# Kernel tuning notes

Measured on AMD Instinct MI355X. Metric: run time of the kernel, lower is better.

Reference implementation:

```python
import math
import jax, jax.numpy as jnp
from jax import lax
import numpy as np

D_MODEL = 1024
BATCH = 8
SEQ = 4096
DEPTH = 2

PLE_DIM = 256
D_FF = 2816
RMS_EPS = 1e-6
N_NORMS = 8

A_GROUPS = 4
A_WIDTH = 256
A_GROUP_DIM = A_WIDTH // A_GROUPS
A_CHUNK = 128

B_GROUPS = 4
B_WIDTH = 256
B_GROUP_DIM = B_WIDTH // B_GROUPS
CONV_W = 4
LRU_C = 8.0

C_HEADS = 8
C_KV_GROUPS = 2
C_HPG = C_HEADS // C_KV_GROUPS
HEAD_DIM = 64
C_WIDTH = C_HEADS * HEAD_DIM
KV_W = C_KV_GROUPS * HEAD_DIM
CMP_LEN = 32
CMP_STRIDE = 16
CMP_HIDDEN = 128
SEL_LEN = 64
SEL_TOP = 16
WINDOW = 512
Q_BLOCK = 64
FORCE_SCORE = 1e4
NEG = -1e30

N_BUCKETS = 32
MAX_DISTANCE = 1024

D_MIX = A_WIDTH + B_WIDTH + C_WIDTH
IN_SPLITS = (A_WIDTH, A_WIDTH, B_WIDTH, B_WIDTH, C_WIDTH, KV_W, KV_W, KV_W, KV_W, KV_W, KV_W, C_HEADS, C_HEADS, C_HEADS)
N_IN = 2 * A_WIDTH + 2 * B_WIDTH + C_WIDTH + 6 * KV_W + 3 * C_HEADS


def rmsnorm(x, g):
    xf = x.astype(jnp.float32)
    y = xf * lax.rsqrt(jnp.mean(xf * xf, axis=-1, keepdims=True) + RMS_EPS)
    return (y * g.astype(jnp.float32)).astype(x.dtype)


def swiglu(x, wg, wu, wd):
    return (jax.nn.silu(x @ wg) * (x @ wu)) @ wd


def t5_bucket(dist):
    n = jnp.maximum(dist, 0)
    max_exact = N_BUCKETS // 2
    nf = jnp.maximum(n, max_exact).astype(jnp.float32)
    large = max_exact + (jnp.log(nf / max_exact) / math.log(MAX_DISTANCE / max_exact)
                         * (N_BUCKETS - max_exact)).astype(jnp.int32)
    large = jnp.minimum(large, N_BUCKETS - 1)
    return jnp.where(n < max_exact, n, large)


def spatial_gating(u, v, norm_g, w_s, b_s):
    bn, s, _ = u.shape
    nc = s // A_CHUNK
    v = rmsnorm(v, norm_g).reshape(bn, nc, A_CHUNK, A_GROUPS, A_GROUP_DIM)
    w = jnp.where(jnp.tril(jnp.ones((A_CHUNK, A_CHUNK), bool)), w_s, 0)
    mixed = jnp.einsum('gts,bcsgd->bctgd', w, v) + b_s.T[None, None, :, :, None]
    return u * mixed.reshape(bn, s, A_WIDTH)


def rg_lru_block(xb, gate, conv_w, conv_b, wa, ba, wx, bx, lam):
    bn, s, w = xb.shape
    xp = jnp.pad(xb, ((0, 0), (CONV_W - 1, 0), (0, 0)))
    xc = sum(xp[:, k:k + s] * conv_w[k] for k in range(CONV_W)) + conv_b
    xg = xc.reshape(bn, s, B_GROUPS, B_GROUP_DIM)
    r = jax.nn.sigmoid(jnp.einsum('bsgi,gij->bsgj', xg, wa).reshape(bn, s, w) + ba)
    i = jax.nn.sigmoid(jnp.einsum('bsgi,gij->bsgj', xg, wx).reshape(bn, s, w) + bx)
    log_a = -LRU_C * r.astype(jnp.float32) * jax.nn.softplus(-lam.astype(jnp.float32))
    a = jnp.exp(log_a)
    b_in = jnp.sqrt(-jnp.expm1(2.0 * log_a)) * (i * xc).astype(jnp.float32)

    def combine(left, right):
        a1, b1 = left
        a2, b2 = right
        return a1 * a2, a2 * b1 + b2

    _, hs = lax.associative_scan(combine, (a, b_in), axis=1)
    return hs.astype(xb.dtype) * jax.nn.gelu(gate)


def compress(k, pos, w1, b1, w2, b2):
    bn, s, g, d = k.shape
    n_cmp = (s - CMP_LEN) // CMP_STRIDE + 1
    idx = jnp.arange(n_cmp)[:, None] * CMP_STRIDE + jnp.arange(CMP_LEN)[None, :]
    blk = k[:, idx] + pos[None, None, :, None, :]
    blk = jnp.moveaxis(blk, 3, 2).reshape(bn, n_cmp, g, CMP_LEN * d)
    return jax.nn.gelu(blk @ w1 + b1) @ w2 + b2


def nsa(q, kc_raw, vc_raw, ks, vs, kw, vw, gc, gs, gw, rel_bias, cmp_pos, cmp_w1, cmp_b1, cmp_w2, cmp_b2):
    bn, s = q.shape[:2]
    G, R, D = C_KV_GROUPS, C_HPG, HEAD_DIM
    n_cmp = (s - CMP_LEN) // CMP_STRIDE + 1
    n_sel = s // SEL_LEN
    top = min(SEL_TOP, n_sel)
    nq = s // Q_BLOCK
    scale = HEAD_DIM ** -0.5

    kc = compress(kc_raw, cmp_pos[0], cmp_w1[0], cmp_b1[0], cmp_w2[0], cmp_b2[0])
    vc = compress(vc_raw, cmp_pos[1], cmp_w1[1], cmp_b1[1], cmp_w2[1], cmp_b2[1])
    cs = jnp.arange(n_cmp) * CMP_STRIDE
    cmp_end = cs + CMP_LEN - 1
    ss = jnp.arange(n_sel) * SEL_LEN
    overlap = jnp.clip(jnp.minimum(cs[:, None] + CMP_LEN, ss[None] + SEL_LEN)
                       - jnp.maximum(cs[:, None], ss[None]), 0, None).astype(jnp.float32) / CMP_LEN
    ks_blk = ks.reshape(bn, n_sel, SEL_LEN, G, D).transpose(0, 3, 1, 2, 4)
    vs_blk = vs.reshape(bn, n_sel, SEL_LEN, G, D).transpose(0, 3, 1, 2, 4)
    kw_pad = jnp.pad(kw, ((0, 0), (WINDOW, 0), (0, 0), (0, 0)))
    vw_pad = jnp.pad(vw, ((0, 0), (WINDOW, 0), (0, 0), (0, 0)))
    rb_heads = rel_bias.astype(jnp.float32).reshape(N_BUCKETS, G, R)
    rb_grp = rb_heads.transpose(1, 0, 2)
    bi = jnp.arange(bn)[:, None, None, None]
    gi = jnp.arange(G)[None, None, :, None]
    gi5 = jnp.arange(G)[None, None, :, None, None]
    j_sel = jnp.arange(n_sel)

    def block_fn(args):
        c, qc = args
        t = c * Q_BLOCK + jnp.arange(Q_BLOCK)
        d_c = t[:, None] - cmp_end[None]
        ok_c = d_c >= 0
        lg = (jnp.einsum('btgrd,bngd->bgrtn', qc, kc).astype(jnp.float32) * scale
              + rb_heads[t5_bucket(d_c)].transpose(2, 3, 0, 1))
        p_c = jax.nn.softmax(jnp.where(ok_c, lg, NEG), axis=-1) * ok_c
        o_c = jnp.einsum('bgrtn,bngd->btgrd', p_c.astype(vc.dtype), vc)
        imp = jnp.einsum('bgrtn,nj->btgj', p_c, overlap)
        blk_t = (t // SEL_LEN)[None, :, None, None]
        forced = (j_sel == 0) | (j_sel == blk_t) | (j_sel == blk_t - 1)
        score = jnp.where(j_sel <= blk_t, jnp.where(forced, FORCE_SCORE, imp), -1.0)
        top_v, top_i = lax.top_k(score, top)
        kg = ks_blk[bi, gi, top_i]
        vg = vs_blk[bi, gi, top_i]
        tok = top_i[..., None] * SEL_LEN + jnp.arange(SEL_LEN)
        d_s = t[None, :, None, None, None] - tok
        ok_s = (d_s >= 0) & (top_v >= 0.0)[..., None]
        bias_s = jnp.moveaxis(rb_grp[gi5, t5_bucket(d_s)], -1, 3)
        lg = jnp.einsum('btgrd,btgkld->btgrkl', qc, kg).astype(jnp.float32) * scale + bias_s
        lg = jnp.where(ok_s[:, :, :, None], lg, NEG)
        p_s = jax.nn.softmax(lg.reshape(bn, Q_BLOCK, G, R, top * SEL_LEN), axis=-1).reshape(lg.shape)
        o_s = jnp.einsum('btgrkl,btgkld->btgrd', p_s.astype(vg.dtype), vg)
        kwc = lax.dynamic_slice_in_dim(kw_pad, c * Q_BLOCK, Q_BLOCK + WINDOW, axis=1)
        vwc = lax.dynamic_slice_in_dim(vw_pad, c * Q_BLOCK, Q_BLOCK + WINDOW, axis=1)
        spos = c * Q_BLOCK - WINDOW + jnp.arange(Q_BLOCK + WINDOW)
        d_w = t[:, None] - spos[None]
        ok_w = (d_w >= 0) & (d_w < WINDOW) & (spos[None] >= 0)
        lg = (jnp.einsum('btgrd,bsgd->bgrts', qc, kwc).astype(jnp.float32) * scale
              + rb_heads[t5_bucket(d_w)].transpose(2, 3, 0, 1))
        p_w = jax.nn.softmax(jnp.where(ok_w, lg, NEG), axis=-1)
        o_w = jnp.einsum('bgrts,bsgd->btgrd', p_w.astype(vwc.dtype), vwc)
        return o_c, o_s, o_w

    q_blocks = jnp.moveaxis(q.reshape(bn, nq, Q_BLOCK, G, R, D), 1, 0)
    o_c, o_s, o_w = lax.map(block_fn, (jnp.arange(nq), q_blocks))

    def unblock(o):
        return jnp.moveaxis(o, 0, 1).reshape(bn, s, C_HEADS, D)

    out = (jax.nn.sigmoid(gc)[..., None] * unblock(o_c)
           + jax.nn.sigmoid(gs)[..., None] * unblock(o_s)
           + jax.nn.sigmoid(gw)[..., None] * unblock(o_w))
    return out.reshape(bn, s, C_WIDTH)


def setup_inputs(seed: int = 0) -> dict:
    key = jax.random.key(seed)
    ks = jax.random.split(key, 26)
    L = DEPTH

    def nrm(k, shape, scale):
        return jax.random.normal(k, shape, jnp.float32) * scale

    lam_u = jax.random.uniform(ks[17], (L, B_WIDTH), jnp.float32, 0.9, 0.999)
    lam_s = lam_u ** (1.0 / LRU_C)
    return {
        "x": nrm(ks[0], (BATCH, SEQ, D_MODEL), 1.0),
        "p": nrm(ks[1], (L, BATCH, SEQ, PLE_DIM), 1.0),
        "rel_bias": nrm(ks[2], (N_BUCKETS, C_HEADS), 0.2),
        "norm_g": 1.0 + nrm(ks[3], (L, N_NORMS, D_MODEL), 0.05),
        "ffn_w_gate": nrm(ks[4], (L, 2, D_MODEL, D_FF), D_MODEL ** -0.5),
        "ffn_w_up": nrm(ks[5], (L, 2, D_MODEL, D_FF), D_MODEL ** -0.5),
        "ffn_w_down": nrm(ks[6], (L, 2, D_FF, D_MODEL), D_FF ** -0.5),
        "w_in": nrm(ks[7], (L, D_MODEL, N_IN), D_MODEL ** -0.5),
        "w_out": nrm(ks[8], (L, D_MIX, D_MODEL), D_MIX ** -0.5),
        "sgu_norm_g": 1.0 + nrm(ks[9], (L, A_WIDTH), 0.05),
        "sgu_w": nrm(ks[10], (L, A_GROUPS, A_CHUNK, A_CHUNK), A_CHUNK ** -0.5),
        "sgu_b": 1.0 + nrm(ks[11], (L, A_GROUPS, A_CHUNK), 0.1),
        "conv_w": nrm(ks[12], (L, CONV_W, B_WIDTH), CONV_W ** -0.5),
        "conv_b": nrm(ks[13], (L, B_WIDTH), 0.01),
        "lru_wa": nrm(ks[14], (L, B_GROUPS, B_GROUP_DIM, B_GROUP_DIM), B_GROUP_DIM ** -0.5),
        "lru_ba": nrm(ks[15], (L, B_WIDTH), 0.01),
        "lru_wx": nrm(ks[16], (L, B_GROUPS, B_GROUP_DIM, B_GROUP_DIM), B_GROUP_DIM ** -0.5),
        "lru_bx": nrm(ks[18], (L, B_WIDTH), 0.01),
        "lru_lambda": jnp.log(lam_s) - jnp.log1p(-lam_s),
        "cmp_pos": nrm(ks[19], (L, 2, CMP_LEN, HEAD_DIM), 0.02),
        "cmp_w1": nrm(ks[20], (L, 2, CMP_LEN * HEAD_DIM, CMP_HIDDEN), (CMP_LEN * HEAD_DIM) ** -0.5),
        "cmp_b1": nrm(ks[21], (L, 2, CMP_HIDDEN), 0.01),
        "cmp_w2": nrm(ks[22], (L, 2, CMP_HIDDEN, HEAD_DIM), CMP_HIDDEN ** -0.5),
        "cmp_b2": nrm(ks[23], (L, 2, HEAD_DIM), 0.01),
        "ple_w_gate": nrm(ks[24], (L, D_MODEL, D_MODEL), D_MODEL ** -0.5),
        "ple_w_proj": nrm(ks[25], (L, PLE_DIM, D_MODEL), PLE_DIM ** -0.5),
    }


def reference(x, p, rel_bias, norm_g, ffn_w_gate, ffn_w_up, ffn_w_down, w_in, w_out,
              sgu_norm_g, sgu_w, sgu_b, conv_w, conv_b, lru_wa, lru_ba, lru_wx, lru_bx, lru_lambda,
              cmp_pos, cmp_w1, cmp_b1, cmp_w2, cmp_b2, ple_w_gate, ple_w_proj):
    bn, s, _ = x.shape
    split_points = np.cumsum(IN_SPLITS)[:-1].tolist()
    h = x
    for i in range(DEPTH):
        g = norm_g[i]
        f = swiglu(rmsnorm(h, g[0]), ffn_w_gate[i, 0], ffn_w_up[i, 0], ffn_w_down[i, 0])
        h = h + 0.5 * rmsnorm(f, g[1])
# ... rest of the reference not shown
```

## Files before the change

### kernel.hip

```cpp
#include <hip/hip_runtime.h>
#include <hip/hip_cooperative_groups.h>
#include <cstdint>
#include <cstdio>
namespace cg = cooperative_groups;

#ifndef MK_FUSED
#define MK_FUSED 1
#endif

typedef unsigned short bf16_t;
typedef short bf16x8 __attribute__((ext_vector_type(8)));
typedef short bf16x4 __attribute__((ext_vector_type(4)));
typedef float f32x4 __attribute__((ext_vector_type(4)));
typedef unsigned long long u64;
typedef unsigned u32x4 __attribute__((ext_vector_type(4)));
typedef unsigned u32x2 __attribute__((ext_vector_type(2)));

constexpr int M_TOK = 32768, DM = 1024, DFF = 2816, NGU = 5632, NIN = 2328, LDZ = 2560, SEQ = 4096;
constexpr int NPHASE = 27;
constexpr int ZC_AU = 0, ZC_AV = 256, ZC_BX = 512, ZC_BG = 768, ZC_Q = 1024, ZC_KC = 1536, ZC_VC = 1664, ZC_KS = 1792, ZC_VS = 1920,
              ZC_KW = 2048, ZC_VW = 2176, ZC_GC = 2304, ZC_GS = 2312, ZC_GW = 2320;

constexpr size_t SZ_WGU = (size_t)NGU * 1024 * 2, SZ_WD = (size_t)1024 * DFF * 2, SZ_WIN = (size_t)LDZ * 1024 * 2, SZ_SQ = (size_t)1024 * 1024 * 2,
                 SZ_WPP = (size_t)1024 * 256 * 2, SZ_CW1 = (size_t)128 * 2048 * 2;
// ... 64 lines not shown
      for (int ps = 0; ps < 4; ++ps) {
        const int i = ps * 16 + (tid >> 4), j = (tid & 15) * 4;
        v[u][ps] = make_float4(0.f, 0.f, 0.f, 0.f);
        if (active && n0 + j < N) v[u][ps] = *(const float4*)(src + (size_t)(k0 + i) * N + n0 + j);
      }
    }
#pragma unroll
    for (int u = 0; u < 3; ++u)
#pragma unroll
      for (int ps = 0; ps < 4; ++ps) {
        const int i = ps * 16 + (tid >> 4), j = (tid & 15) * 4;
        float* d = lds + u * 4160 + i * 65 + j; d[0] = v[u][ps].x; d[1] = v[u][ps].y; d[2] = v[u][ps].z; d[3] = v[u][ps].w;
      }
    __syncthreads();
#pragma unroll
    for (int u = 0; u < 3; ++u) {
      const int tile = t0 + hb * 3 + u, tk = tile / ntn, tn = tile - tk * ntn, k0 = tk * 64, n0 = tn * 64;
      const int j = tid >> 2, kq = tid & 3, n = n0 + j;
      if (tile < nt && n < N) {
        const float* l = lds + u * 4160;
        unsigned w[8];
#pragma unroll
        for (int q = 0; q < 8; ++q) w[q] = pk2(l[(kq * 16 + 2 * q) * 65 + j], l[(kq * 16 + 2 * q + 1) * 65 + j]);
        bf16_t* o = dst + (size_t)((n >> 4) * rs + (n & 15) + ro) * ldd + k0 + kq * 16;
        u32x4 w0, w1; w0.x = w[0]; w0.y = w[1]; w0.z = w[2]; w0.w = w[3]; w1.x = w[4]; w1.y = w[5]; w1.z = w[6]; w1.w = w[7];
        *(u32x4*)o = w0; *(u32x4*)(o + 8) = w1;
      }
    }
    __syncthreads();
  }
}

struct RowRegs { float4 h[4]; u32x2 f[4]; };
__device__ __forceinline__ void rn_load(RowRegs& R, const float* hin, const bf16_t* f, int row, int lane) {
#pragma unroll
  for (int i = 0; i < 4; ++i) R.h[i] = *(const float4*)(hin + (size_t)row * 1024 + i * 256 + lane * 4);
  if (f) {
#pragma unroll
    for (int i = 0; i < 4; ++i) R.f[i] = *(const u32x2*)(f + (size_t)row * 1024 + i * 256 + lane * 4);
  }
}
__device__ __forceinline__ void rn_proc(RowRegs& R, float* hout, bool has_f, float scale, const float* gpost, const float* gpre, bf16_t* a, int row, int lane) {
  if (has_f) {
    float fv[4][4]; float ss = 0.f;
#pragma unroll
    for (int i = 0; i < 4; ++i) {
      fv[i][0] = __uint_as_float(R.f[i].x << 16); fv[i][1] = __uint_as_float(R.f[i].x & 0xffff0000u);
      fv[i][2] = __uint_as_float(R.f[i].y << 16); fv[i][3] = __uint_as_float(R.f[i].y & 0xffff0000u);
      ss += fv[i][0] * fv[i][0] + fv[i][1] * fv[i][1] + fv[i][2] * fv[i][2] + fv[i][3] * fv[i][3];
    }
    ss = wave_sum(ss);
    const float r = rsqrtf(ss * (1.f / 1024.f) + 1e-6f) * scale;
#pragma unroll
    for (int i = 0; i < 4; ++i) { const float4 g = *(const float4*)(gpost + i * 256 + lane * 4);
      R.h[i].x += fv[i][0] * r * g.x; R.h[i].y += fv[i][1] * r * g.y; R.h[i].z += fv[i][2] * r * g.z; R.h[i].w += fv[i][3] * r * g.w; }
  }
  if (hout) {
#pragma unroll
    for (int i = 0; i < 4; ++i) *(float4*)(hout + (size_t)row * 1024 + i * 256 + lane * 4) = R.h[i];
  }
  if (a) {
    float ss = 0.f;
#pragma unroll
    for (int i = 0; i < 4; ++i) ss += R.h[i].x * R.h[i].x + R.h[i].y * R.h[i].y + R.h[i].z * R.h[i].z + R.h[i].w * R.h[i].w;
    ss = wave_sum(ss);
    const float r = rsqrtf(ss * (1.f / 1024.f) + 1e-6f);
#pragma unroll
    for (int i = 0; i < 4; ++i) { const float4 g = *(const float4*)(gpre + i * 256 + lane * 4);
      u32x2 o; o.x = pk2(R.h[i].x * r * g.x, R.h[i].y * r * g.y); o.y = pk2(R.h[i].z * r * g.z, R.h[i].w * r * g.w);
      *(u32x2*)(a + (size_t)row * 1024 + i * 256 + lane * 4) = o; }
  }
}
__device__ __forceinline__ void resnorm_phase(const float* hin, float* hout, const bf16_t* f, float scale, const float* gpost, const float* gpre, bf16_t* a) {
  const int tid = TIDX, lane = tid & 63, stride = gridDim.x * 8;
  int r0 = blockIdx.x * 8 + (tid >> 6), r1 = r0 + stride;
  RowRegs A, B;
  if (r0 < M_TOK) rn_load(A, hin, f, r0, lane);
  for (;;) {
    if (r0 >= M_TOK) break;
    if (r1 < M_TOK) rn_load(B, hin, f, r1, lane);
    rn_proc(A, hout, f != nullptr, scale, gpost, gpre, a, r0, lane);
    r0 += 2 * stride;
    if (r1 >= M_TOK) break;
    if (r0 < M_TOK) rn_load(A, hin, f, r0, lane);
    rn_proc(B, hout, f != nullptr, scale, gpost, gpre, a, r1, lane);
    r1 += 2 * stride;
  }
}

__device__ __forceinline__ void prep_phase(const Params& P, char* ldsc) {
  char* ws = P.ws;
  for (int l = 0; l < 2; ++l) {
    for (int j = 0; j < 2; ++j) {
      const int lj = l * 2 + j;
      bf16_t* wgu = (bf16_t*)(ws + OFF_WGU + lj * SZ_WGU);
      tr_cvt(P.ffn_wg + (size_t)lj * 1024 * DFF, DFF, 1024, wgu, 1024, 32, 0, ldsc);
      tr_cvt(P.ffn_wu + (size_t)lj * 1024 * DFF, DFF, 1024, wgu, 1024, 32, 16, ldsc);
      tr_cvt(P.ffn_wd + (size_t)lj * DFF * 1024, 1024, DFF, (bf16_t*)(ws + OFF_WD + lj * SZ_WD), DFF, 16, 0, ldsc);
      tr_cvt(P.cmp_w1 + (size_t)lj * 2048 * 128, 128, 2048, (bf16_t*)(ws + OFF_CW1 + lj * SZ_CW1), 2048, 16, 0, ldsc);
    }
    tr_cvt(P.w_in + (size_t)l * 1024 * NIN, NIN, 1024, (bf16_t*)(ws + OFF_WIN + l * SZ_WIN), 1024, 16, 0, ldsc);
    tr_cvt(P.w_out + (size_t)l * 1024 * 1024, 1024, 1024, (bf16_t*)(ws + OFF_WOUT + l * SZ_SQ), 1024, 16, 0, ldsc);
    tr_cvt(P.ple_wg + (size_t)l * 1024 * 1024, 1024, 1024, (bf16_t*)(ws + OFF_WPG + l * SZ_SQ), 1024, 16, 0, ldsc);
    tr_cvt(P.ple_wp + (size_t)l * 256 * 1024, 1024, 256, (bf16_t*)(ws + OFF_WPP + l * SZ_WPP), 256, 16, 0, ldsc);
    for (int g = 0; g < 4; ++g) {
      tr_cvt(P.lru_wa + (size_t)(l * 4 + g) * 4096, 64, 64, (bf16_t*)(ws + OFF_WAT) + (l * 4 + g) * 4096, 64, 16, 0, ldsc);
      tr_cvt(P.lru_wx + (size_t)(l * 4 + g) * 4096, 64, 64, (bf16_t*)(ws + OFF_WXT) + (l * 4 + g) * 4096, 64, 16, 0, ldsc);
    }
  }
  const int tid = TIDX, gtid = blockIdx.x * 512 + tid, gn = gridDim.x * 512;
  for (int i = gtid; i < 2 * (LDZ - NIN) * 1024 / 8; i += gn) {
    const int l = i / ((LDZ - NIN) * 128), r = i - l * ((LDZ - NIN) * 128);
    *(f32x4*)((bf16_t*)(ws + OFF_WIN + l * SZ_WIN) + (size_t)NIN * 1024 + (size_t)r * 8) = zero4();
  }
  for (int i = gtid; i < 2 * 4 * 128 * 128; i += gn) { const int t = (i >> 7) & 127, s2 = i & 127; ((bf16_t*)(ws + OFF_SGUW))[i] = (s2 <= t) ? f2bf(P.sgu_w[i]) : (bf16_t)0; }
  for (int i = gtid; i < 2 * M_TOK * 256 / 4; i += gn) { const float4 v = ((const float4*)P.p)[i]; uint2 o; o.x = pk2(v.x, v.y); o.y = pk2(v.z, v.w); ((uint2*)(ws + OFF_PBF))[i] = o; }
  {
    float* lds = (float*)(ldsc + HBLK * 65536);
    for (int u = blockIdx.x; u < 4; u += gridDim.x) {
      const int t2 = HTID, kq = t2 >> 5, jq = t2 & 31;
      const float* w1 = P.cmp_w1 + (size_t)u * 2048 * 128; const float* pos = P.cmp_pos + (size_t)u * 2048;
      float4 sacc = make_float4(0.f, 0.f, 0.f, 0.f);
      for (int k = kq * 256; k < kq * 256 + 256; ++k) { const float pv = pos[k]; const float4 w = *(const float4*)(w1 + (size_t)k * 128 + jq * 4); sacc.x += pv * w.x; sacc.y += pv * w.y; sacc.z += pv * w.z; sacc.w += pv * w.w; }
      __syncthreads();
      lds[kq * 128 + jq * 4 + 0] = sacc.x; lds[kq * 128 + jq * 4 + 1] = sacc.y; lds[kq * 128 + jq * 4 + 2] = sacc.z; lds[kq * 128 + jq * 4 + 3] = sacc.w;
      __syncthreads();
      if (t2 < 128) { float t = P.cmp_b1[u * 128 + t2]; for (int q = 0; q < 8; ++q) t += lds[q * 128 + t2]; ((float*)(ws + OFF_CB1))[u * 128 + t2] = t; }
      __syncthreads();
    }
  }
  resnorm_phase(P.x, nullptr, nullptr, 0.f, nullptr, P.norm_g, (bf16_t*)(ws + OFF_A));
}

constexpr int G8_HT = 128 * 64;
__device__ __forceinline__ int g8_lds_byte(int r, int c) { const int st = (r >> 4) * 2 + (c >> 5), rr = r & 15, cc = c & 31, ob = rr * 64 + cc * 2; return st * 1024 + (ob ^ (((ob >> 9) & 1) << 5)); }
__device__ __forceinline__ void g8_stage_rc(int b, int& R, int& C) { const int st = b / 1024, sb = b % 1024, swz = sb ^ (((sb >> 9) & 1) << 5); R = (st >> 1) * 16 + swz / 64; C = (st & 1) * 32 + (swz % 64) / 2; }

__device__ __forceinline__ void gemm_core(f32x4 (&acc)[2][2][4][2], const bf16_t* __restrict__ A, int lda, const bf16_t* __restrict__ Bt, int ldb, int K, char* ldsc) {
  bf16_t* shm = (bf16_t*)ldsc;
  const int tid = TIDX, wid = tid >> 6, lane = tid & 63, wr = wid >> 2, wc = wid & 3, fr = lane & 15, fq = lane >> 4;
  int sr0, sc0;
  g8_stage_rc(tid * 16, sr0, sc0);
  const bf16_t* gA0 = A + (size_t)sr0 * lda + sc0;
  const bf16_t* gB0 = Bt + (size_t)sr0 * ldb + sc0;
  const size_t a64 = (size_t)64 * lda, b64 = (size_t)64 * ldb;
  const int lane_off = (fr * 64 + fq * 16) ^ ((((fr * 64 + fq * 16) >> 9) & 1) << 5);
  const char* ldA = ldsc + wr * 8192 + lane_off;
  const char* ldB = ldsc + 65536 + wc * 4096 + lane_off;
#define SA(b, h) (shm + ((b) * 2 + (h)) * G8_HT)
#define SB(b, h) (shm + (4 + (b) * 2 + (h)) * G8_HT)
#define STAGE_A(P, h, kt) { const bf16_t* g_ = gA0 + (size_t)(h) * 2 * a64 + (kt) * 64; glds16(g_, (char*)(P) + tid * 16); glds16(g_ + a64, (char*)(P) + tid * 16 + 8192); }
#define STAGE_B(P, h, kt) { const bf16_t* g_ = gB0 + (size_t)(h) * 2 * b64 + (kt) * 64; glds16(g_, (char*)(P) + tid * 16); glds16(g_ + b64, (char*)(P) + tid * 16 + 8192); }
#define LDA(dst, b, h) _Pragma("unroll") for (int m = 0; m < 4; ++m) _Pragma("unroll") for (int k = 0; k < 2; ++k) \
    dst[m][k] = *reinterpret_cast<const bf16x8*>(ldA + ((b) * 2 + (h)) * 16384 + (m * 2 + k) * 1024)
#define LDB(dst, b, h) _Pragma("unroll") for (int n = 0; n < 2; ++n) _Pragma("unroll") for (int k = 0; k < 2; ++k) \
    dst[n][k] = *reinterpret_cast<const bf16x8*>(ldB + ((b) * 2 + (h)) * 16384 + (n * 2 + k) * 1024)
#define MMA(ai, bj, At_, Bt_) do { __builtin_amdgcn_s_setprio(1); \
    _Pragma("unroll") for (int m = 0; m < 4; ++m) _Pragma("unroll") for (int n = 0; n < 2; ++n) _Pragma("unroll") for (int k = 0; k < 2; ++k) \
      acc[ai][bj][m][n] = mfma16(Bt_[n][k], At_[m][k], acc[ai][bj][m][n]); \
    __builtin_amdgcn_s_setprio(0); } while (0)
#define WAIT_V(n) asm volatile("s_waitcnt vmcnt(" #n ")" ::: "memory")
#define WAIT_L(n) asm volatile("s_waitcnt lgkmcnt(" #n ")" ::: "memory")
#define BAR __builtin_amdgcn_s_barrier()
#define SCHED __builtin_amdgcn_sched_barrier(0)
  bf16x8 At[4][2], B0[2][2], B1[2][2];
  const int nt = K >> 6;
  STAGE_B(SB(0, 0), 0, 0); STAGE_A(SA(0, 0), 0, 0);
  STAGE_B(SB(0, 1), 1, 0); STAGE_A(SA(0, 1), 1, 0);
  if (wr == 1) BAR;
  WAIT_V(4); BAR;
  STAGE_B(SB(1, 0), 0, 1); STAGE_A(SA(1, 0), 0, 1); STAGE_B(SB(1, 1), 1, 1);
  WAIT_V(6); BAR;
#pragma nounroll
  for (int t = 0; t < nt - 2; t += 2) {
    LDB(B0, 0, 0); SCHED; LDA(At, 0, 0); STAGE_A(SA(1, 1), 1, t + 1);
    WAIT_L(8); BAR; WAIT_L(0); MMA(0, 0, At, B0); BAR; SCHED;
    LDB(B1, 0, 1); STAGE_B(SB(0, 0), 0, t + 2);
    BAR; WAIT_L(0); MMA(0, 1, At, B1); BAR;
    LDA(At, 0, 1); STAGE_A(SA(0, 0), 0, t + 2);
    BAR; WAIT_L(0); MMA(1, 0, At, B0); BAR; SCHED;
    STAGE_B(SB(0, 1), 1, t + 2);
    WAIT_V(6); BAR; MMA(1, 1, At, B1); BAR;
    LDB(B0, 1, 0); SCHED; LDA(At, 1, 0); STAGE_A(SA(0, 1), 1, t + 2);
    WAIT_L(8); BAR; WAIT_L(0); MMA(0, 0, At, B0); BAR; SCHED;
    LDB(B1, 1, 1); STAGE_B(SB(1, 0), 0, t + 3);
    BAR; WAIT_L(0); MMA(0, 1, At, B1); BAR;
    LDA(At, 1, 1); STAGE_A(SA(1, 0), 0, t + 3);
    BAR; WAIT_L(0); MMA(1, 0, At, B0); BAR; SCHED;
    STAGE_B(SB(1, 1), 1, t + 3);
    WAIT_V(6); BAR; MMA(1, 1, At, B1); BAR;
  }
  { LDB(B0, 0, 0); LDA(At, 0, 0); STAGE_A(SA(1, 1), 1, nt - 1);
    BAR; WAIT_L(0); MMA(0, 0, At, B0); BAR;
    LDB(B1, 0, 1); BAR; WAIT_L(0); MMA(0, 1, At, B1); BAR;
    LDA(At, 0, 1); WAIT_V(4); BAR; WAIT_L(0); MMA(1, 0, At, B0); MMA(1, 1, At, B1); BAR; }
  { LDB(B0, 1, 0); LDA(At, 1, 0); WAIT_V(2); BAR; WAIT_L(0); MMA(0, 0, At, B0); BAR;
    LDB(B1, 1, 1); WAIT_V(0); BAR; WAIT_L(0); MMA(0, 1, At, B1); BAR;
    LDA(At, 1, 1); BAR; WAIT_L(0); MMA(1, 0, At, B0); MMA(1, 1, At, B1); BAR; }
  if (wr == 0) BAR;
  BAR;
#undef SA
#undef SB
#undef STAGE_A
#undef STAGE_B
#undef LDA
#undef LDB
#undef MMA
#undef WAIT_V
#undef WAIT_L
#undef BAR
#undef SCHED
}

template <class F> __device__ __forceinline__ void gemm_sched(int TN, F&& f) {
  const int npc = (TN + 1) >> 1, npatch = 8 * npc, xcd = blockIdx.x & 7, slot = blockIdx.x >> 3, nslot = gridDim.x >> 3;
  for (int pid = xcd; pid < npatch; pid += 8) {
    const int pr = pid / npc, pc = pid - pr * npc;
    for (int s = slot; s < 32; s += nslot) {
      const int tm = pr * 16 + (s & 15), tn = pc * 2 + (s >> 4);
      if (tn < TN) f(tm, tn);
    }
  }
}

#define GEMM_LANE const int tid_ = TIDX, lane_ = tid_ & 63, wid_ = tid_ >> 6, wr = wid_ >> 2, wc = wid_ & 3, fr = lane_ & 15, fq = lane_ >> 4
#define GEMM_EPI_LOOP _Pragma("unroll") for (int ai = 0; ai < 2; ++ai) _Pragma("unroll") for (int m = 0; m < 4; ++m) _Pragma("unroll") for (int bj = 0; bj < 2; ++bj)

__device__ __forceinline__ void gemm_up_phase(const bf16_t* a, const bf16_t* wgu, bf16_t* act, char* lds) {
  gemm_sched(NGU / 256, [&](int tm, int tn) {
    f32x4 acc[2][2][4][2];
    _Pragma("unroll") for (int i0 = 0; i0 < 2; ++i0) _Pragma("unroll") for (int i1 = 0; i1 < 2; ++i1) _Pragma("unroll") for (int i2 = 0; i2 < 4; ++i2) _Pragma("unroll") for (int i3 = 0; i3 < 2; ++i3) acc[i0][i1][i2][i3] = zero4();
    gemm_core(acc, a + (size_t)tm * 256 * 1024, 1024, wgu + (size_t)tn * 256 * 1024, 1024, 1024, lds);
    GEMM_LANE;
    GEMM_EPI_LOOP {
      const int row = tm * 256 + ai * 128 + wr * 64 + m * 16 + fr;
      const int col = tn * 128 + bj * 64 + wc * 16 + 4 * fq;
      const f32x4 g = acc[ai][bj][m][0], u = acc[ai][bj][m][1];
      uint2 o; o.x = pk2(silu_f(g[0]) * u[0], silu_f(g[1]) * u[1]); o.y = pk2(silu_f(g[2]) * u[2], silu_f(g[3]) * u[3]);
      *(uint2*)(act + (size_t)row * DFF + col) = o;
    }
  });
}

__device__ __forceinline__ void gemm_f32_phase(const bf16_t* A, int lda, const bf16_t* Bt, int K, float* out, char* lds) {
  gemm_sched(4, [&](int tm, int tn) {
    f32x4 acc[2][2][4][2];
    _Pragma("unroll") for (int i0 = 0; i0 < 2; ++i0) _Pragma("unroll") for (int i1 = 0; i1 < 2; ++i1) _Pragma("unroll") for (int i2 = 0; i2 < 4; ++i2) _Pragma("unroll") for (int i3 = 0; i3 < 2; ++i3) acc[i0][i1][i2][i3] = zero4();
    gemm_core(acc, A + (size_t)tm * 256 * lda, lda, Bt + (size_t)tn * 256 * K, K, K, lds);
    GEMM_LANE;
    GEMM_EPI_LOOP {
      const int row = tm * 256 + ai * 128 + wr * 64 + m * 16 + fr;
#pragma unroll
      for (int n = 0; n < 2; ++n) *(f32x4*)(out + (size_t)row * 1024 + tn * 256 + bj * 128 + wc * 32 + n * 16 + 4 * fq) = acc[ai][bj][m][n];
    }
  });
}

__device__ __forceinline__ void gemm_bf16_phase(const bf16_t* A, int lda, const bf16_t* Bt, int K, int TN, bf16_t* out, int ldo, char* lds) {
  gemm_sched(TN, [&](int tm, int tn) {
    f32x4 acc[2][2][4][2];
    _Pragma("unroll") for (int i0 = 0; i0 < 2; ++i0) _Pragma("unroll") for (int i1 = 0; i1 < 2; ++i1) _Pragma("unroll") for (int i2 = 0; i2 < 4; ++i2) _Pragma("unroll") for (int i3 = 0; i3 < 2; ++i3) acc[i0][i1][i2][i3] = zero4();
    gemm_core(acc, A + (size_t)tm * 256 * lda, lda, Bt + (size_t)tn * 256 * K, K, K, lds);
    GEMM_LANE;
    GEMM_EPI_LOOP {
      const int row = tm * 256 + ai * 128 + wr * 64 + m * 16 + fr;
#pragma unroll
      for (int n = 0; n < 2; ++n) {
        uint2 o; o.x = pk2(acc[ai][bj][m][n][0], acc[ai][bj][m][n][1]); o.y = pk2(acc[ai][bj][m][n][2], acc[ai][bj][m][n][3]);
        *(uint2*)(out + (size_t)row * ldo + tn * 256 + bj * 128 + wc * 32 + n * 16 + 4 * fq) = o;
      }
    }
  });
}

__device__ __forceinline__ void gemm_ple_phase(const bf16_t* a, const bf16_t* wpg, const bf16_t* pp, bf16_t* out, char* lds) {
  gemm_sched(4, [&](int tm, int tn) {
    f32x4 acc[2][2][4][2];
    _Pragma("unroll") for (int i0 = 0; i0 < 2; ++i0) _Pragma("unroll") for (int i1 = 0; i1 < 2; ++i1) _Pragma("unroll") for (int i2 = 0; i2 < 4; ++i2) _Pragma("unroll") for (int i3 = 0; i3 < 2; ++i3) acc[i0][i1][i2][i3] = zero4();
    gemm_core(acc, a + (size_t)tm * 256 * 1024, 1024, wpg + (size_t)tn * 256 * 1024, 1024, 1024, lds);
    GEMM_LANE;
    GEMM_EPI_LOOP {
      const int row = tm * 256 + ai * 128 + wr * 64 + m * 16 + fr;
#pragma unroll
      for (int n = 0; n < 2; ++n) {
        const int col = tn * 256 + bj * 128 + wc * 32 + n * 16 + 4 * fq;
        const u32x2 pv = *(const u32x2*)(pp + (size_t)row * 1024 + col);
        const f32x4 av = acc[ai][bj][m][n];
        u32x2 o;
        o.x = pk2(sigm(av[0]) * __uint_as_float(pv.x << 16), sigm(av[1]) * __uint_as_float(pv.x & 0xffff0000u));
        o.y = pk2(sigm(av[2]) * __uint_as_float(pv.y << 16), sigm(av[3]) * __uint_as_float(pv.y & 0xffff0000u));
        *(u32x2*)(out + (size_t)row * 1024 + col) = o;
      }
    }
  });
}

__device__ __forceinline__ void mixA_item(const Params& P, int layer, int idx, const bf16_t* z, bf16_t* y, char* lds) {
  const int g = idx & 3, bc = idx >> 2, tok0 = bc * 128;
  const int tid = HTID, lane = tid & 63, w = tid >> 6, fr = lane & 15, fq = lane >> 4;
  bf16_t* vT = (bf16_t*)lds;
  const float* ng = P.sgu_ng + layer * 256;
  {
    const int s = tid >> 1, half = tid & 1;
    const bf16_t* zr = z + (size_t)(tok0 + s) * LDZ + ZC_AV;
    float ss = 0.f;
#pragma unroll 4
    for (int i = 0; i < 16; ++i) { float v[8]; unpack8(*(const u32x4*)(zr + half * 128 + i * 8), v);
#pragma unroll
      for (int e = 0; e < 8; ++e) { const float t = gelu_t(v[e]); ss += t * t; } }
    ss += __shfl_xor(ss, 1);
    const float rs = rsqrtf(ss * (1.f / 256.f) + 1e-6f);
#pragma unroll
// ... 417 lines not shown
    NSA_RESET();
    int zg;
    if (br == 0) {
      nsa_branch<2>(0, 0, U, z + tokb * LDZ + ZC_KS + g * 64, z + tokb * LDZ + ZC_VS + g * 64, LDZ, t, hp * 2, mymask, Qf, O, m, l, inv, impw, lds);
      zg = ZC_GS;
    } else {
      const int kt0 = c > 8 ? c - 8 : 0;
      nsa_branch<3>(kt0, c - kt0 + 1, 0ull, z + tokb * LDZ + ZC_KW + g * 64, z + tokb * LDZ + ZC_VW + g * 64, LDZ, t, hp * 2, 0ull, Qf, O, m, l, inv, impw, lds);
      zg = ZC_GW;
    }
#pragma unroll
    for (int r = 0; r < 2; ++r) {
      float lt = l[r]; lt += __shfl_xor(lt, 16); lt += __shfl_xor(lt, 32);
      const float gt = sigm(bf2f(zq[zg + hb + r])) * (lt > 0.f ? 1.f / lt : 0.f);
#pragma unroll
      for (int df = 0; df < 4; ++df) {
        bf16_t* yp = yo + r * 64 + df * 16;
        const u32x2 pr = *(const u32x2*)yp;
        u32x2 o; o.x = pk2(__uint_as_float(pr.x << 16) + O[df][r][0] * gt, __uint_as_float(pr.x & 0xffff0000u) + O[df][r][1] * gt);
        o.y = pk2(__uint_as_float(pr.y << 16) + O[df][r][2] * gt, __uint_as_float(pr.y & 0xffff0000u) + O[df][r][3] * gt);
        *(u32x2*)yp = o;
      }
    }
  }
  __syncthreads();
}

__device__ __forceinline__ void run_phase(const Params& P, int ph, char* lds) {
  char* ws = P.ws;
  asm volatile("" : "+s"(ws));
  bf16_t* abuf = (bf16_t*)(ws + OFF_A);
  bf16_t* big = (bf16_t*)(ws + OFF_BIG);
  bf16_t* fbuf = (bf16_t*)(ws + OFF_F);
  float* hsl = (float*)(ws + OFF_F); float* Pc = hsl + (size_t)M_TOK * 256;
  bf16_t* kcv = (bf16_t*)(ws + OFF_KC);
  float* carryP = (float*)(ws + OFF_CARRY); float* carryH = carryP + 8 * 4 * 64 * 64;
  if (ph == 0) { prep_phase(P, lds); return; }
  const int layer = (ph - 1) / 13, sp = (ph - 1) % 13;
  const float* ng = P.norm_g + (size_t)layer * 8 * 1024;
#ifdef ONLY_SP
  if (sp != ONLY_SP) return;
#endif
  switch (sp) {
    case 0: case 8: {
      const int lj = layer * 2 + (sp == 8);
      gemm_up_phase(abuf, (const bf16_t*)(ws + OFF_WGU + lj * SZ_WGU), big, lds);
    } break;
    case 1: case 9: {
      const int lj = layer * 2 + (sp == 9);
      gemm_bf16_phase(big, DFF, (const bf16_t*)(ws + OFF_WD + lj * SZ_WD), DFF, 4, fbuf, 1024, lds);
    } break;
    case 2: resnorm_phase(layer == 0 ? P.x : P.out, P.out, fbuf, 0.5f, ng + 1 * 1024, ng + 2 * 1024, abuf); break;
    case 3: gemm_bf16_phase(abuf, 1024, (const bf16_t*)(ws + OFF_WIN + layer * SZ_WIN), 1024, LDZ / 256, big, LDZ, lds); break;
    case 4: {
      const int hb = HBLK; char* hl = lds + hb * 65536;
      for (int it = blockIdx.x * 2 + hb; it < 512; it += gridDim.x * 2) compress_item(P, layer, it, big, kcv, hl);
      for (int it = blockIdx.x * 2 + hb; it < 1024; it += gridDim.x * 2) mixA_item(P, layer, it, big, abuf, hl);
      for (int it = blockIdx.x * 2 + hb; it < 2048; it += gridDim.x * 2) mixB1_item(P, layer, it, big, hsl, Pc, carryP, carryH, hl);
    } break;
    case 5: {
      nsa_tables(P, blockIdx.x & 1, lds);
      for (int it = blockIdx.x; it < 1024; it += gridDim.x) {
        const int rnd = it / 256, pos = it % 256;
        const int c = (rnd & 1) ? (rnd >> 1) * 16 + (pos >> 4) : 63 - (rnd >> 1) * 16 - (pos >> 4);
        const int bg = pos & 15;
        nsa_item(P, bg >> 1, bg & 1, c, big, kcv, abuf, lds);
      }
      const int hb = HBLK;
      for (int it = blockIdx.x * 2 + hb; it < 2048; it += gridDim.x * 2) mixB2_item(it, big, hsl, Pc, carryP, carryH, abuf);
    } break;
    case 6: gemm_bf16_phase(abuf, 1024, (const bf16_t*)(ws + OFF_WOUT + layer * SZ_SQ), 1024, 4, fbuf, 1024, lds); break;
    case 7: resnorm_phase(P.out, P.out, fbuf, 1.0f, ng + 3 * 1024, ng + 4 * 1024, abuf); break;
    case 10:
      gemm_bf16_phase((const bf16_t*)(ws + OFF_PBF) + (size_t)layer * M_TOK * 256, 256, (const bf16_t*)(ws + OFF_WPP + layer * SZ_WPP), 256, 4, big, 1024, lds);
      resnorm_phase(P.out, P.out, fbuf, 0.5f, ng + 5 * 1024, ng + 6 * 1024, abuf);
      break;
    case 11: gemm_ple_phase(abuf, (const bf16_t*)(ws + OFF_WPG + layer * SZ_SQ), big, fbuf, lds); break;
    case 12: resnorm_phase(P.out, P.out, fbuf, 1.0f, ng + 7 * 1024, layer == 0 ? P.norm_g + 8 * 1024 : nullptr, layer == 0 ? abuf : nullptr); break;
  }
}

#define XB_TMO      128
#define XB_XCNT(j)  (256  + 64 * (j))
#define XB_XSUB(j)  (1280 + 64 * (j))
#define XB_XGEN(j)  (2304 + 64 * (j))
#define XB_TOP      3328
#define XB_TOPGEN   3392
#define XCD_BAR_WORDS 3456
#define XB_SPIN_CAP (1u << 20)
#define LAS __attribute__((address_space(3)))
__device__ __forceinline__ unsigned xb_ld(unsigned* p)              { return __hip_atomic_load(p, __ATOMIC_RELAXED, __HIP_MEMORY_SCOPE_AGENT); }
__device__ __forceinline__ unsigned xb_add(unsigned* p, unsigned v) { return __hip_atomic_fetch_add(p, v, __ATOMIC_RELAXED, __HIP_MEMORY_SCOPE_AGENT); }
__device__ __forceinline__ unsigned xb_xcc_id() { return (unsigned)__builtin_amdgcn_s_getreg((3 << 11) | 20) & 0xFu; }
#define XB_SPIN(cond, bar) do { unsigned _sp = 0; while (cond) { __builtin_amdgcn_s_sleep(1); \
    if ((++_sp & 255u) == 0u) { if (xb_ld(&(bar)[XB_TMO])) break; if (_sp > XB_SPIN_CAP) { atomicAdd(&(bar)[XB_TMO], 1u); break; } } } } while (0)
struct XcdBarrier { unsigned* bar; unsigned x; volatile LAS unsigned* st; };
__device__ __forceinline__ XcdBarrier xcd_barrier_post(unsigned* bar, volatile LAS unsigned* st) {
    XcdBarrier b; b.bar = bar; b.x = xb_xcc_id(); b.st = st;
    if (threadIdx.x == 0) (void)xb_add(&bar[XB_XCNT(b.x)], 1u);
    return b;
}
__device__ __forceinline__ void xcd_barrier_complete(unsigned* bar, unsigned x, unsigned& nloc, unsigned& nx) {
    const unsigned G = gridDim.x * gridDim.y * gridDim.z;
    unsigned sum, cnt, mine, sp = 0u;
    for (;;) {
        sum = 0u; cnt = 0u; mine = 0u;
#pragma unroll
        for (unsigned j = 0; j < 16; ++j) { const unsigned c = xb_ld(&bar[XB_XCNT(j)]); sum += c; cnt += (c > 0u) ? 1u : 0u; mine = (j == x) ? c : mine; }
        if (sum == G) break;
        __builtin_amdgcn_s_sleep(1);
        if ((++sp & 255u) == 0u) { if (xb_ld(&bar[XB_TMO])) break; if (sp > XB_SPIN_CAP) { atomicAdd(&bar[XB_TMO], 1u); break; } }
// ... 79 lines not shown
```

Measured before the change: 5.503 ms.

## Store residual stream in bf16 and prefetch next GEMM tile across epilogue

The residual stream h now lives in a bf16 workspace buffer instead of the fp32 output, written as fp32 only in the last resnorm phase. This halves residual read and write traffic in every resnorm phase. Separately, the GEMM tile scheduler becomes an iterator so the first global-to-LDS stages of the next tile are issued before the current tile's epilogue, overlapping load latency with epilogue stores. The bf16 residual adds rounding error that accumulates across layers and may affect accuracy.

Result: no change. 5.470 ms (-0.6%).

```diff
diff --git a/kernel.hip b/kernel.hip
--- a/kernel.hip
+++ b/kernel.hip
@@ -120,15 +120,21 @@
 }
 
 struct RowRegs { float4 h[4]; u32x2 f[4]; };
-__device__ __forceinline__ void rn_load(RowRegs& R, const float* hin, const bf16_t* f, int row, int lane) {
-#pragma unroll
-  for (int i = 0; i < 4; ++i) R.h[i] = *(const float4*)(hin + (size_t)row * 1024 + i * 256 + lane * 4);
+__device__ __forceinline__ void rn_load(RowRegs& R, const float* hin32, const bf16_t* hin16, const bf16_t* f, int row, int lane) {
+  if (hin32) {
+#pragma unroll
+    for (int i = 0; i < 4; ++i) R.h[i] = *(const float4*)(hin32 + (size_t)row * 1024 + i * 256 + lane * 4);
+  } else {
+#pragma unroll
+    for (int i = 0; i < 4; ++i) { const u32x2 v = *(const u32x2*)(hin16 + (size_t)row * 1024 + i * 256 + lane * 4);
+      R.h[i].x = __uint_as_float(v.x << 16); R.h[i].y = __uint_as_float(v.x & 0xffff0000u); R.h[i].z = __uint_as_float(v.y << 16); R.h[i].w = __uint_as_float(v.y & 0xffff0000u); }
+  }
   if (f) {
 #pragma unroll
     for (int i = 0; i < 4; ++i) R.f[i] = *(const u32x2*)(f + (size_t)row * 1024 + i * 256 + lane * 4);
   }
 }
-__device__ __forceinline__ void rn_proc(RowRegs& R, float* hout, bool has_f, float scale, const float* gpost, const float* gpre, bf16_t* a, int row, int lane) {
+__device__ __forceinline__ void rn_proc(RowRegs& R, float* hout32, bf16_t* hout16, bool has_f, float scale, const float* gpost, const float* gpre, bf16_t* a, int row, int lane) {
   if (has_f) {
     float fv[4][4]; float ss = 0.f;
 #pragma unroll
@@ -143,9 +149,13 @@
     for (int i = 0; i < 4; ++i) { const float4 g = *(const float4*)(gpost + i * 256 + lane * 4);
       R.h[i].x += fv[i][0] * r * g.x; R.h[i].y += fv[i][1] * r * g.y; R.h[i].z += fv[i][2] * r * g.z; R.h[i].w += fv[i][3] * r * g.w; }
   }
-  if (hout) {
-#pragma unroll
-    for (int i = 0; i < 4; ++i) *(float4*)(hout + (size_t)row * 1024 + i * 256 + lane * 4) = R.h[i];
+  if (hout32) {
+#pragma unroll
+    for (int i = 0; i < 4; ++i) *(float4*)(hout32 + (size_t)row * 1024 + i * 256 + lane * 4) = R.h[i];
+  }
+  if (hout16) {
+#pragma unroll
+    for (int i = 0; i < 4; ++i) { u32x2 o; o.x = pk2(R.h[i].x, R.h[i].y); o.y = pk2(R.h[i].z, R.h[i].w); *(u32x2*)(hout16 + (size_t)row * 1024 + i * 256 + lane * 4) = o; }
   }
   if (a) {
     float ss = 0.f;
@@ -159,19 +169,19 @@
       *(u32x2*)(a + (size_t)row * 1024 + i * 256 + lane * 4) = o; }
   }
 }
-__device__ __forceinline__ void resnorm_phase(const float* hin, float* hout, const bf16_t* f, float scale, const float* gpost, const float* gpre, bf16_t* a) {
+__device__ __forceinline__ void resnorm_phase(const float* hin32, const bf16_t* hin16, float* hout32, bf16_t* hout16, const bf16_t* f, float scale, const float* gpost, const float* gpre, bf16_t* a) {
   const int tid = TIDX, lane = tid & 63, stride = gridDim.x * 8;
   int r0 = blockIdx.x * 8 + (tid >> 6), r1 = r0 + stride;
   RowRegs A, B;
-  if (r0 < M_TOK) rn_load(A, hin, f, r0, lane);
+  if (r0 < M_TOK) rn_load(A, hin32, hin16, f, r0, lane);
   for (;;) {
     if (r0 >= M_TOK) break;
-    if (r1 < M_TOK) rn_load(B, hin, f, r1, lane);
-    rn_proc(A, hout, f != nullptr, scale, gpost, gpre, a, r0, lane);
+    if (r1 < M_TOK) rn_load(B, hin32, hin16, f, r1, lane);
+    rn_proc(A, hout32, hout16, f != nullptr, scale, gpost, gpre, a, r0, lane);
     r0 += 2 * stride;
     if (r1 >= M_TOK) break;
-    if (r0 < M_TOK) rn_load(A, hin, f, r0, lane);
-    rn_proc(B, hout, f != nullptr, scale, gpost, gpre, a, r1, lane);
+    if (r0 < M_TOK) rn_load(A, hin32, hin16, f, r0, lane);
+    rn_proc(B, hout32, hout16, f != nullptr, scale, gpost, gpre, a, r1, lane);
     r1 += 2 * stride;
   }
 }
@@ -217,13 +227,14 @@
       __syncthreads();
     }
   }
-  resnorm_phase(P.x, nullptr, nullptr, 0.f, nullptr, P.norm_g, (bf16_t*)(ws + OFF_A));
+  resnorm_phase(P.x, nullptr, nullptr, nullptr, nullptr, 0.f, nullptr, P.norm_g, (bf16_t*)(ws + OFF_A));
 }
 
 constexpr int G8_HT = 128 * 64;
 __device__ __forceinline__ int g8_lds_byte(int r, int c) { const int st = (r >> 4) * 2 + (c >> 5), rr = r & 15, cc = c & 31, ob = rr * 64 + cc * 2; return st * 1024 + (ob ^ (((ob >> 9) & 1) << 5)); }
 __device__ __forceinline__ void g8_stage_rc(int b, int& R, int& C) { const int st = b / 1024, sb = b % 1024, swz = sb ^ (((sb >> 9) & 1) << 5); R = (st >> 1) * 16 + swz / 64; C = (st & 1) * 32 + (swz % 64) / 2; }
 
+template <bool ISSUE_ONLY, bool PRE_ISSUED>
 __device__ __forceinline__ void gemm_core(f32x4 (&acc)[2][2][4][2], const bf16_t* __restrict__ A, int lda, const bf16_t* __restrict__ Bt, int ldb, int K, char* ldsc) {
   bf16_t* shm = (bf16_t*)ldsc;
   const int tid = TIDX, wid = tid >> 6, lane = tid & 63, wr = wid >> 2, wc = wid & 3, fr = lane & 15, fq = lane >> 4;
@@ -253,10 +264,14 @@
 #define SCHED __builtin_amdgcn_sched_barrier(0)
   bf16x8 At[4][2], B0[2][2], B1[2][2];
   const int nt = K >> 6;
-  STAGE_B(SB(0, 0), 0, 0); STAGE_A(SA(0, 0), 0, 0);
-  STAGE_B(SB(0, 1), 1, 0); STAGE_A(SA(0, 1), 1, 0);
+  if (!PRE_ISSUED) {
+    STAGE_B(SB(0, 0), 0, 0); STAGE_A(SA(0, 0), 0, 0);
+    STAGE_B(SB(0, 1), 1, 0); STAGE_A(SA(0, 1), 1, 0);
+  }
+  if (ISSUE_ONLY) return;
   if (wr == 1) BAR;
-  WAIT_V(4); BAR;
+  if (PRE_ISSUED) { WAIT_V(0); } else { WAIT_V(4); }
+  BAR;
   STAGE_B(SB(1, 0), 0, 1); STAGE_A(SA(1, 0), 0, 1); STAGE_B(SB(1, 1), 1, 1);
   WAIT_V(6); BAR;
 #pragma nounroll
@@ -300,72 +315,76 @@
 #undef SCHED
 }
 
-template <class F> __device__ __forceinline__ void gemm_sched(int TN, F&& f) {
-  const int npc = (TN + 1) >> 1, npatch = 8 * npc, xcd = blockIdx.x & 7, slot = blockIdx.x >> 3, nslot = gridDim.x >> 3;
-  for (int pid = xcd; pid < npatch; pid += 8) {
-    const int pr = pid / npc, pc = pid - pr * npc;
-    for (int s = slot; s < 32; s += nslot) {
-      const int tm = pr * 16 + (s & 15), tn = pc * 2 + (s >> 4);
-      if (tn < TN) f(tm, tn);
-    }
-  }
-}
+struct TileIt {
+  int TN, npc, npatch, slot, nslot, pid, s, tm, tn;
+  __device__ __forceinline__ void init(int TN_) { TN = TN_; npc = (TN + 1) >> 1; npatch = 8 * npc; slot = blockIdx.x >> 3; nslot = gridDim.x >> 3; pid = blockIdx.x & 7; s = slot - nslot; }
+  __device__ __forceinline__ bool next() {
+    for (;;) {
+      s += nslot;
+      if (s >= 32) { s = slot; pid += 8; }
+      if (pid >= npatch) return false;
+      const int pr = pid / npc, pc = pid - pr * npc;
+      tm = pr * 16 + (s & 15); tn = pc * 2 + (s >> 4);
+      if (tn < TN) return true;
+    }
+  }
+};
 
 #define GEMM_LANE const int tid_ = TIDX, lane_ = tid_ & 63, wid_ = tid_ >> 6, wr = wid_ >> 2, wc = wid_ & 3, fr = lane_ & 15, fq = lane_ >> 4
 #define GEMM_EPI_LOOP _Pragma("unroll") for (int ai = 0; ai < 2; ++ai) _Pragma("unroll") for (int m = 0; m < 4; ++m) _Pragma("unroll") for (int bj = 0; bj < 2; ++bj)
 
+template <class Epi> __device__ __forceinline__ void gemm_phase(const bf16_t* A, int lda, const bf16_t* Bt, int ldb, int K, int TN, char* lds, Epi&& epi) {
+  TileIt it; it.init(TN);
+  bool have = it.next();
+  f32x4 acc[2][2][4][2];
+  if (have) gemm_core<true, false>(acc, A + (size_t)it.tm * 256 * lda, lda, Bt + (size_t)it.tn * 256 * ldb, ldb, K, lds);
+  while (have) {
+    const int tm = it.tm, tn = it.tn;
+#pragma unroll
+    for (int i0 = 0; i0 < 2; ++i0)
+#pragma unroll
+      for (int i1 = 0; i1 < 2; ++i1)
+#pragma unroll
+        for (int i2 = 0; i2 < 4; ++i2)
+#pragma unroll
+          for (int i3 = 0; i3 < 2; ++i3) acc[i0][i1][i2][i3] = zero4();
+    gemm_core<false, true>(acc, A + (size_t)tm * 256 * lda, lda, Bt + (size_t)tn * 256 * ldb, ldb, K, lds);
+    have = it.next();
+    if (have) { f32x4 dummy[2][2][4][2]; gemm_core<true, false>(dummy, A + (size_t)it.tm * 256 * lda, lda, Bt + (size_t)it.tn * 256 * ldb, ldb, K, lds); }
+    epi(acc, tm, tn);
+  }
+  asm volatile("s_waitcnt vmcnt(0)" ::: "memory");
+}
+
 __device__ __forceinline__ void gemm_up_phase(const bf16_t* a, const bf16_t* wgu, bf16_t* act, char* lds) {
-  gemm_sched(NGU / 256, [&](int tm, int tn) {
-    f32x4 acc[2][2][4][2];
-    _Pragma("unroll") for (int i0 = 0; i0 < 2; ++i0) _Pragma("unroll") for (int i1 = 0; i1 < 2; ++i1) _Pragma("unroll") for (int i2 = 0; i2 < 4; ++i2) _Pragma("unroll") for (int i3 = 0; i3 < 2; ++i3) acc[i0][i1][i2][i3] = zero4();
-    gemm_core(acc, a + (size_t)tm * 256 * 1024, 1024, wgu + (size_t)tn * 256 * 1024, 1024, 1024, lds);
+  gemm_phase(a, 1024, wgu, 1024, 1024, NGU / 256, lds, [&](f32x4 (&acc)[2][2][4][2], int tm, int tn) {
     GEMM_LANE;
     GEMM_EPI_LOOP {
       const int row = tm * 256 + ai * 128 + wr * 64 + m * 16 + fr;
       const int col = tn * 128 + bj * 64 + wc * 16 + 4 * fq;
       const f32x4 g = acc[ai][bj][m][0], u = acc[ai][bj][m][1];
-      uint2 o; o.x = pk2(silu_f(g[0]) * u[0], silu_f(g[1]) * u[1]); o.y = pk2(silu_f(g[2]) * u[2], silu_f(g[3]) * u[3]);
-      *(uint2*)(act + (size_t)row * DFF + col) = o;
+      u32x2 o; o.x = pk2(silu_f(g[0]) * u[0], silu_f(g[1]) * u[1]); o.y = pk2(silu_f(g[2]) * u[2], silu_f(g[3]) * u[3]);
+      *(u32x2*)(act + (size_t)row * DFF + col) = o;
     }
   });
 }
 
-__device__ __forceinline__ void gemm_f32_phase(const bf16_t* A, int lda, const bf16_t* Bt, int K, float* out, char* lds) {
-  gemm_sched(4, [&](int tm, int tn) {
-    f32x4 acc[2][2][4][2];
-    _Pragma("unroll") for (int i0 = 0; i0 < 2; ++i0) _Pragma("unroll") for (int i1 = 0; i1 < 2; ++i1) _Pragma("unroll") for (int i2 = 0; i2 < 4; ++i2) _Pragma("unroll") for (int i3 = 0; i3 < 2; ++i3) acc[i0][i1][i2][i3] = zero4();
-    gemm_core(acc, A + (size_t)tm * 256 * lda, lda, Bt + (size_t)tn * 256 * K, K, K, lds);
+__device__ __forceinline__ void gemm_bf16_phase(const bf16_t* A, int lda, const bf16_t* Bt, int K, int TN, bf16_t* out, int ldo, char* lds) {
+  gemm_phase(A, lda, Bt, K, K, TN, lds, [&](f32x4 (&acc)[2][2][4][2], int tm, int tn) {
     GEMM_LANE;
     GEMM_EPI_LOOP {
       const int row = tm * 256 + ai * 128 + wr * 64 + m * 16 + fr;
 #pragma unroll
-      for (int n = 0; n < 2; ++n) *(f32x4*)(out + (size_t)row * 1024 + tn * 256 + bj * 128 + wc * 32 + n * 16 + 4 * fq) = acc[ai][bj][m][n];
+      for (int n = 0; n < 2; ++n) {
+        u32x2 o; o.x = pk2(acc[ai][bj][m][n][0], acc[ai][bj][m][n][1]); o.y = pk2(acc[ai][bj][m][n][2], acc[ai][bj][m][n][3]);
+        *(u32x2*)(out + (size_t)row * ldo + tn * 256 + bj * 128 + wc * 32 + n * 16 + 4 * fq) = o;
+      }
     }
   });
 }
 
-__device__ __forceinline__ void gemm_bf16_phase(const bf16_t* A, int lda, const bf16_t* Bt, int K, int TN, bf16_t* out, int ldo, char* lds) {
-  gemm_sched(TN, [&](int tm, int tn) {
-    f32x4 acc[2][2][4][2];
-    _Pragma("unroll") for (int i0 = 0; i0 < 2; ++i0) _Pragma("unroll") for (int i1 = 0; i1 < 2; ++i1) _Pragma("unroll") for (int i2 = 0; i2 < 4; ++i2) _Pragma("unroll") for (int i3 = 0; i3 < 2; ++i3) acc[i0][i1][i2][i3] = zero4();
-    gemm_core(acc, A + (size_t)tm * 256 * lda, lda, Bt + (size_t)tn * 256 * K, K, K, lds);
-    GEMM_LANE;
-    GEMM_EPI_LOOP {
-      const int row = tm * 256 + ai * 128 + wr * 64 + m * 16 + fr;
-#pragma unroll
-      for (int n = 0; n < 2; ++n) {
-        uint2 o; o.x = pk2(acc[ai][bj][m][n][0], acc[ai][bj][m][n][1]); o.y = pk2(acc[ai][bj][m][n][2], acc[ai][bj][m][n][3]);
-        *(uint2*)(out + (size_t)row * ldo + tn * 256 + bj * 128 + wc * 32 + n * 16 + 4 * fq) = o;
-      }
-    }
-  });
-}
-
 __device__ __forceinline__ void gemm_ple_phase(const bf16_t* a, const bf16_t* wpg, const bf16_t* pp, bf16_t* out, char* lds) {
-  gemm_sched(4, [&](int tm, int tn) {
-    f32x4 acc[2][2][4][2];
-    _Pragma("unroll") for (int i0 = 0; i0 < 2; ++i0) _Pragma("unroll") for (int i1 = 0; i1 < 2; ++i1) _Pragma("unroll") for (int i2 = 0; i2 < 4; ++i2) _Pragma("unroll") for (int i3 = 0; i3 < 2; ++i3) acc[i0][i1][i2][i3] = zero4();
-    gemm_core(acc, a + (size_t)tm * 256 * 1024, 1024, wpg + (size_t)tn * 256 * 1024, 1024, 1024, lds);
+  gemm_phase(a, 1024, wpg, 1024, 1024, 4, lds, [&](f32x4 (&acc)[2][2][4][2], int tm, int tn) {
     GEMM_LANE;
     GEMM_EPI_LOOP {
       const int row = tm * 256 + ai * 128 + wr * 64 + m * 16 + fr;
@@ -849,6 +868,7 @@
   bf16_t* abuf = (bf16_t*)(ws + OFF_A);
   bf16_t* big = (bf16_t*)(ws + OFF_BIG);
   bf16_t* fbuf = (bf16_t*)(ws + OFF_F);
+  bf16_t* h16 = (bf16_t*)(ws + OFF_F + (size_t)M_TOK * 1024 * 2);
   float* hsl = (float*)(ws + OFF_F); float* Pc = hsl + (size_t)M_TOK * 256;
   bf16_t* kcv = (bf16_t*)(ws + OFF_KC);
   float* carryP = (float*)(ws + OFF_CARRY); float* carryH = carryP + 8 * 4 * 64 * 64;
@@ -867,7 +887,7 @@
       const int lj = layer * 2 + (sp == 9);
       gemm_bf16_phase(big, DFF, (const bf16_t*)(ws + OFF_WD + lj * SZ_WD), DFF, 4, fbuf, 1024, lds);
     } break;
-    case 2: resnorm_phase(layer == 0 ? P.x : P.out, P.out, fbuf, 0.5f, ng + 1 * 1024, ng + 2 * 1024, abuf); break;
+    case 2: resnorm_phase(layer == 0 ? P.x : nullptr, h16, nullptr, h16, fbuf, 0.5f, ng + 1 * 1024, ng + 2 * 1024, abuf); break;
     case 3: gemm_bf16_phase(abuf, 1024, (const bf16_t*)(ws + OFF_WIN + layer * SZ_WIN), 1024, LDZ / 256, big, LDZ, lds); break;
     case 4: {
       const int hb = HBLK; char* hl = lds + hb * 65536;
@@ -887,13 +907,13 @@
       for (int it = blockIdx.x * 2 + hb; it < 2048; it += gridDim.x * 2) mixB2_item(it, big, hsl, Pc, carryP, carryH, abuf);
     } break;
     case 6: gemm_bf16_phase(abuf, 1024, (const bf16_t*)(ws + OFF_WOUT + layer * SZ_SQ), 1024, 4, fbuf, 1024, lds); break;
-    case 7: resnorm_phase(P.out, P.out, fbuf, 1.0f, ng + 3 * 1024, ng + 4 * 1024, abuf); break;
+    case 7: resnorm_phase(nullptr, h16, nullptr, h16, fbuf, 1.0f, ng + 3 * 1024, ng + 4 * 1024, abuf); break;
     case 10:
       gemm_bf16_phase((const bf16_t*)(ws + OFF_PBF) + (size_t)layer * M_TOK * 256, 256, (const bf16_t*)(ws + OFF_WPP + layer * SZ_WPP), 256, 4, big, 1024, lds);
-      resnorm_phase(P.out, P.out, fbuf, 0.5f, ng + 5 * 1024, ng + 6 * 1024, abuf);
+      resnorm_phase(nullptr, h16, nullptr, h16, fbuf, 0.5f, ng + 5 * 1024, ng + 6 * 1024, abuf);
       break;
     case 11: gemm_ple_phase(abuf, (const bf16_t*)(ws + OFF_WPG + layer * SZ_SQ), big, fbuf, lds); break;
-    case 12: resnorm_phase(P.out, P.out, fbuf, 1.0f, ng + 7 * 1024, layer == 0 ? P.norm_g + 8 * 1024 : nullptr, layer == 0 ? abuf : nullptr); break;
+    case 12: resnorm_phase(nullptr, h16, layer == 0 ? nullptr : P.out, layer == 0 ? h16 : nullptr, fbuf, 1.0f, ng + 7 * 1024, layer == 0 ? P.norm_g + 8 * 1024 : nullptr, layer == 0 ? abuf : nullptr); break;
   }
 }
 
```
